# Kernel optimization log

Measured on AMD Instinct MI355X. Metric: run time of the kernel, lower is better.

Reference implementation:

```python
import jax, jax.numpy as jnp
from jax import lax
import numpy as np

D_MODEL = 1024
BATCH = 4
SEQ = 8192
DEPTH = 4

GRID_W = 64
CTX_LEN = 256
N_MIXERS = 4
D_FF = -(-8 * D_MODEL // (3 * 256)) * 256
DEEPNORM_ALPHA = (2 * DEPTH) ** 0.25
DEEPNORM_BETA = (8 * DEPTH) ** -0.25
LN_EPS = 1e-5
RMS_EPS = 1e-6
ROPE_BASE = 10000.0
CHUNK = 64
NEG_INF = -1e30

RET_HEADS = 4
RET_DK = D_MODEL // RET_HEADS
RET_DV = 2 * RET_DK
NA_HEADS = 16
NA_DH = D_MODEL // NA_HEADS
NA_WIN_ROWS = 8
NA_WIN_COLS = 16
NA_QBLOCK_W = 16
NA_BAND_W = NA_QBLOCK_W + NA_WIN_COLS
MLA_HEADS = 16
MLA_NOPE = 64
MLA_ROPE = 32
MLA_V = 64
MLA_Q_LORA = 512
MLA_KV_LORA = 256
MLA_QBLOCK = 128
HG_EXPAND = 128
HG_HEADS = D_MODEL // HG_EXPAND
HG_DI = D_MODEL // HG_HEADS
HG_FDIM = HG_HEADS * HG_EXPAND


def layer_norm(x, g, b):
    xf = x.astype(jnp.float32)
    xc = xf - jnp.mean(xf, -1, keepdims=True)
    var = jnp.mean(xc * xc, -1, keepdims=True)
    return (xc * lax.rsqrt(var + LN_EPS) * g.astype(jnp.float32) + b.astype(jnp.float32)).astype(x.dtype)


def rms_norm(x, g=None):
    xf = x.astype(jnp.float32)
    y = xf * lax.rsqrt(jnp.mean(xf * xf, -1, keepdims=True) + RMS_EPS)
    if g is not None:
        y = y * g.astype(jnp.float32)
    return y.astype(x.dtype)


def modulate(h, shift, scale):
    return h * (1 + scale) + shift


def axial_rope(n_tokens, rot_dim):
    t = jnp.arange(n_tokens)
    rows = (t // GRID_W).astype(jnp.float32)
    cols = (t % GRID_W).astype(jnp.float32)
    n_freq = rot_dim // 4
    inv = ROPE_BASE ** (-jnp.arange(n_freq, dtype=jnp.float32) / n_freq)
    ang = jnp.concatenate([rows[:, None] * inv, cols[:, None] * inv], -1)
    return jnp.cos(ang)[:, None, :], jnp.sin(ang)[:, None, :]


def apply_rope(x, cos, sin):
    x1, x2 = jnp.split(x.astype(jnp.float32), 2, axis=-1)
    return jnp.concatenate([x1 * cos - x2 * sin, x1 * sin + x2 * cos], -1).astype(x.dtype)


def chunk_gla(q, k, v, log_f, s0):
    B, H, L, dk = q.shape
    dv = v.shape[-1]
    n = L // CHUNK

    def to_chunks(a):
        return a.astype(jnp.float32).reshape(B, H, n, CHUNK, a.shape[-1]).transpose(2, 0, 1, 3, 4)

    mask = jnp.tril(jnp.ones((CHUNK, CHUNK), bool))

    def step(S, inp):
        qi, ki, vi, gi = inp
        b = jnp.cumsum(gi, axis=-2)
        b_last = b[..., -1:, :]
        q_d = qi * jnp.exp(b)
        att = jnp.where(mask, jnp.einsum('bhtk,bhsk->bhts', q_d, ki * jnp.exp(-b)), 0.0)
        o = jnp.einsum('bhts,bhsv->bhtv', att, vi) + jnp.einsum('bhtk,bhkv->bhtv', q_d, S)
        S_new = jnp.exp(b_last[..., 0, :])[..., None] * S + jnp.einsum('bhsk,bhsv->bhkv', ki * jnp.exp(b_last - b), vi)
        return S_new, o

    S_fin, oc = lax.scan(step, s0, (to_chunks(q), to_chunks(k), to_chunks(v), to_chunks(log_f)))
    return oc.transpose(1, 2, 0, 3, 4).reshape(B, H, L, dv), S_fin


def bidirectional_scan(ctx_terms, lat_terms):
    qc, kcf, kcb, vc, gcf, gcb = ctx_terms
    ql, klf, klb, vl, glf, glb = lat_terms
    B, H, _, dk = qc.shape
    s0 = jnp.zeros((B, H, dk, vc.shape[-1]), jnp.float32)
    flip = lambda t: jnp.flip(t, axis=2)
    o_cf, s_cf = chunk_gla(qc, kcf, vc, gcf, s0)
    o_cb, s_cb = chunk_gla(flip(qc), flip(kcb), flip(vc), flip(gcb), s0)
    o_lf, _ = chunk_gla(ql, klf, vl, glf, s_cf)
    o_lb, _ = chunk_gla(flip(ql), flip(klb), flip(vl), flip(glb), s_cb)
    return o_cf + flip(o_cb), o_lf + flip(o_lb)


def retention_mixer(a_ctx, a_lat, w_in, decay_param, w_out, want_ctx):
    B, L, _ = a_lat.shape
    hk, hv = RET_HEADS * RET_DK, RET_HEADS * RET_DV
    log_gamma = -jnp.exp(decay_param.astype(jnp.float32))

    def project(a, rope):
        n = a.shape[1]
        q, k, v, g = jnp.split(a @ w_in, [hk, 2 * hk, 2 * hk + hv], axis=-1)
        q = q.reshape(B, n, RET_HEADS, RET_DK)
        k = k.reshape(B, n, RET_HEADS, RET_DK)
        if rope is not None:
            q, k = apply_rope(q, *rope), apply_rope(k, *rope)
        k = k * RET_DK ** -0.5
        v = v.reshape(B, n, RET_HEADS, RET_DV)
        decay = lambda lg: jnp.broadcast_to(lg[None, :, None, None], (B, RET_HEADS, n, RET_DK))
        qh, kh, vh = (t.transpose(0, 2, 1, 3) for t in (q, k, v))
        return (qh, kh, kh, vh, decay(log_gamma[0]), decay(log_gamma[1])), g

    ctx_terms, g_ctx = project(a_ctx, None)
    lat_terms, g_lat = project(a_lat, axial_rope(L, RET_DK))
    o_ctx, o_lat = bidirectional_scan(ctx_terms, lat_terms)

    def readout(o, g):
        n = o.shape[2]
        y = rms_norm(o).transpose(0, 2, 1, 3).reshape(B, n, hv).astype(g.dtype)
        return (jax.nn.silu(g) * y) @ w_out

    return (readout(o_ctx, g_ctx) if want_ctx else None), readout(o_lat, g_lat)


def neighbourhood_mixer(a_ctx, a_lat, w_qkv, rpb, w_out, want_ctx):
    B, L, _ = a_lat.shape
    Lc = a_ctx.shape[1]
    rows = L // GRID_W
    wr = min(NA_WIN_ROWS, rows)
    scale = NA_DH ** -0.5
    q, k, v = jnp.split(a_lat @ w_qkv, 3, axis=-1)
    grid = lambda t: t.reshape(B, rows, GRID_W, NA_HEADS, NA_DH)
    q, k, v = grid(q * scale), grid(k), grid(v)
    qc, kc, vc = (t.reshape(B, Lc, NA_HEADS, NA_DH) for t in jnp.split(a_ctx @ w_qkv, 3, axis=-1))

    n_cb = GRID_W // NA_QBLOCK_W
    band0 = np.clip(np.arange(n_cb) * NA_QBLOCK_W - NA_WIN_COLS // 2, 0, GRID_W - NA_BAND_W)
    kcol = band0[:, None] + np.arange(NA_BAND_W)
    qcol = np.arange(GRID_W).reshape(n_cb, NA_QBLOCK_W)
    wstart = np.clip(qcol - NA_WIN_COLS // 2, 0, GRID_W - NA_WIN_COLS)
    kc3 = kcol[:, None, :]
    col_ok = (kc3 >= wstart[..., None]) & (kc3 < wstart[..., None] + NA_WIN_COLS)
    c_idx = np.clip(kc3 - qcol[..., None] + NA_WIN_COLS - 1, 0, 2 * NA_WIN_COLS - 2)

    def row(r):
        rs = jnp.clip(r - wr // 2, 0, rows - wr)
        qr = lax.dynamic_index_in_dim(q, r, axis=1, keepdims=False).reshape(B, n_cb, NA_QBLOCK_W, NA_HEADS, NA_DH)
        kb = lax.dynamic_slice_in_dim(k, rs, wr, axis=1)[:, :, kcol]
        vb = lax.dynamic_slice_in_dim(v, rs, wr, axis=1)[:, :, kcol]
        r_idx = rs + jnp.arange(wr) - r + NA_WIN_ROWS - 1
        bias = rpb[:, r_idx[None, None, :, None], c_idx[:, :, None, :]]
        s_lat = jnp.einsum('bnqhd,brnkhd->bhnqrk', qr, kb).astype(jnp.float32) + bias[None].astype(jnp.float32)
        s_lat = jnp.where(col_ok[:, :, None, :], s_lat, NEG_INF).reshape(B, NA_HEADS, n_cb, NA_QBLOCK_W, wr * NA_BAND_W)
        s_ctx = jnp.einsum('bnqhd,bchd->bhnqc', qr, kc).astype(jnp.float32)
        p = jax.nn.softmax(jnp.concatenate([s_lat, s_ctx], -1), -1).astype(v.dtype)
        p_lat = p[..., :wr * NA_BAND_W].reshape(B, NA_HEADS, n_cb, NA_QBLOCK_W, wr, NA_BAND_W)
        o = jnp.einsum('bhnqrk,brnkhd->bnqhd', p_lat, vb) + jnp.einsum('bhnqc,bchd->bnqhd', p[..., wr * NA_BAND_W:], vc)
        return o.reshape(B, GRID_W, NA_HEADS * NA_DH)

    o_lat = lax.map(row, jnp.arange(rows)).transpose(1, 0, 2, 3).reshape(B, L, NA_HEADS * NA_DH)
    y_ctx = None
    if want_ctx:
        s = jnp.einsum('bqhd,bkhd->bhqk', qc * scale, kc).astype(jnp.float32)
        p = jax.nn.softmax(s, -1).astype(vc.dtype)
        y_ctx = jnp.einsum('bhqk,bkhd->bqhd', p, vc).reshape(B, Lc, NA_HEADS * NA_DH) @ w_out
    return y_ctx, o_lat @ w_out


def mla_mixer(a_ctx, a_lat, w_down, q_norm, kv_norm, w_uq, w_ukv, w_out, want_ctx):
    B, L, _ = a_lat.shape
    scale = (MLA_NOPE + MLA_ROPE) ** -0.5

    def project(a, rope):
        n = a.shape[1]
        cq, ckv, kr = jnp.split(a @ w_down, [MLA_Q_LORA, MLA_Q_LORA + MLA_KV_LORA], axis=-1)
        q = (rms_norm(cq, q_norm) @ w_uq).reshape(B, n, MLA_HEADS, MLA_NOPE + MLA_ROPE)
        kv = (rms_norm(ckv, kv_norm) @ w_ukv).reshape(B, n, MLA_HEADS, MLA_NOPE + MLA_V)
        q_nope, q_rope = jnp.split(q, [MLA_NOPE], axis=-1)
        k_nope, v = jnp.split(kv, [MLA_NOPE], axis=-1)
        kr = kr[:, :, None, :]
        if rope is not None:
            q_rope, kr = apply_rope(q_rope, *rope), apply_rope(kr, *rope)
        q = jnp.concatenate([q_nope, q_rope], -1) * scale
        k = jnp.concatenate([k_nope, jnp.broadcast_to(kr, (B, n, MLA_HEADS, MLA_ROPE))], -1)
        return q, k, v

    qc, kc, vc = project(a_ctx, None)
    ql, kl, vl = project(a_lat, axial_rope(L, MLA_ROPE))
    k_all = jnp.concatenate([kc, kl], axis=1)
    v_all = jnp.concatenate([vc, vl], axis=1)

    def attend(qb, keys, vals):
        s = jnp.einsum('bqhd,bkhd->bhqk', qb, keys).astype(jnp.float32)
        p = jax.nn.softmax(s, -1).astype(vals.dtype)
        return jnp.einsum('bhqk,bkhd->bqhd', p, vals)

    nb = L // MLA_QBLOCK
    qblocks = ql.reshape(B, nb, MLA_QBLOCK, MLA_HEADS, MLA_NOPE + MLA_ROPE).transpose(1, 0, 2, 3, 4)
    o = lax.map(lambda qb: attend(qb, k_all, v_all), qblocks)
    o_lat = o.transpose(1, 0, 2, 3, 4).reshape(B, L, MLA_HEADS * MLA_V)
    y_ctx = attend(qc, kc, vc).reshape(B, -1, MLA_HEADS * MLA_V) @ w_out if want_ctx else None
    return y_ctx, o_lat @ w_out


def hgrn2_mixer(a_ctx, a_lat, w_in, lower_bounds, norm_g, w_out, layer_idx, want_ctx):
    B = a_lat.shape[0]
    lb_soft = jax.nn.softmax(lower_bounds.astype(jnp.float32), axis=0)
    lb = (jnp.cumsum(lb_soft, axis=0) - lb_soft[0])[layer_idx]

    def project(a):
        n = a.shape[1]
        q, f_f, f_b, i, g = jnp.split(a @ w_in, [HG_FDIM, 2 * HG_FDIM, 3 * HG_FDIM, 3 * HG_FDIM + HG_HEADS * HG_DI], axis=-1)
        heads = lambda t, d: t.reshape(B, n, HG_HEADS, d).transpose(0, 2, 1, 3)
        q = heads(jax.nn.silu(q), HG_EXPAND) * HG_EXPAND ** -0.5

        def gate(f):
            forget = lb + (1 - lb) * jax.nn.sigmoid(f.astype(jnp.float32))
            return heads(1 - forget, HG_EXPAND), heads(jnp.log(forget), HG_EXPAND)

        kf, gf = gate(f_f)
        kb, gb = gate(f_b)
        return (q, kf, kb, heads(i, HG_DI), gf, gb), g
# ... rest of the reference not shown
```

## Files before the change

kernel.hip:

```cpp
#include <hip/hip_runtime.h>
#include <hip/hip_cooperative_groups.h>
#include <cstdio>
#include <cstdint>
namespace cg = cooperative_groups;

#define DI __device__ __forceinline__
DI int tid_() { int t = threadIdx.x; asm volatile("" : "+v"(t)); return t; }
typedef unsigned short bf16_t;
typedef short bf16x8 __attribute__((ext_vector_type(8)));
typedef short s16x4 __attribute__((ext_vector_type(4)));
typedef float f32x4 __attribute__((ext_vector_type(4)));
typedef float f32x16 __attribute__((ext_vector_type(16)));
typedef unsigned u32x4 __attribute__((ext_vector_type(4)));
typedef unsigned u32x2 __attribute__((ext_vector_type(2)));

constexpr int NTHR = 512;
constexpr int T_ALL = 33792, PB = 8448, LC = 256, LL = 8192, DM = 1024, FF = 2816;
constexpr float ALPHA = 1.681792830507429f;
constexpr float LOG2E = 1.4426950408889634f;
constexpr size_t MiB = 1048576;

struct Params {
  const float *x, *c, *ctx, *cctx, *ada_w, *ada_b, *ln_g, *ln_b, *w13, *w2;
  const float *ret_w_in, *ret_decay, *ret_w_out, *na_w_qkv, *na_rpb, *na_w_out;
// ... 568 lines not shown
    for (int e = tid; e < 465; e += NTHR) rl[e] = p.na_rpb[h * 465 + e];
    u32x4 rw[9];
#pragma unroll 1
    for (int j = 0; j < 16; ++j) {
      int ln = lane, tt = tid; asm volatile("" : "+v"(ln), "+v"(tt)); const int gg = ln >> 4, ll = ln & 15;
      const int r0 = qtr * 32 + 2 * j, rs0 = clampi(r0 - 4, 0, 120), r = r0 + (w >> 2), n = w & 3, rs = clampi(r - 4, 0, 120), dr = rs - rs0, band0 = clampi(16 * n - 8, 0, 32);
      const int qpos = LC + r * 64 + n * 16 + ll;
#pragma unroll
      for (int i = 0; i < 9; ++i) { const int e = tt + NTHR * i; rw[i] = *(const u32x4*)(kbase + (size_t)(rs0 * 64 + (e >> 3)) * 1024 + (e & 7) * 8); }
      __syncthreads();
#pragma unroll
      for (int i = 0; i < 9; ++i) { const int e = tt + NTHR * i; *(u32x4*)(W + (e >> 3) * NWK + (e & 7) * 8) = rw[i]; }
      __syncthreads();
      const bf16_t* qp = Q + (tokbase + qpos) * 1024 + h * 64 + gg * 8;
      const bf16x8 q0 = *(const bf16x8*)qp, q1 = *(const bf16x8*)(qp + 32);
      f32x4 S[32];
#pragma unroll
      for (int kt = 0; kt < 32; ++kt) {
        f32x4 s;
        if (kt < 16) {
          const bf16_t* kp = W + ((dr + (kt >> 1)) * 64 + band0 + 16 * (kt & 1) + ll) * NWK + gg * 8;
          s = mfma16(*(const bf16x8*)kp, q0, (f32x4){0.f, 0.f, 0.f, 0.f}); s = mfma16(*(const bf16x8*)(kp + 32), q1, s);
          const int qcol = 16 * n + ll, wstart = clampi(qcol - 8, 0, 48); const float* bp = rl + (rs + (kt >> 1) - r + 7) * 31;
#pragma unroll
          for (int rr = 0; rr < 4; ++rr) { const int kcol = band0 + 16 * (kt & 1) + 4 * gg + rr; const bool ok = kcol >= wstart && kcol < wstart + 16;
            s[rr] = ok ? (s[rr] + bp[clampi(kcol - qcol + 15, 0, 30)]) * LOG2E : -1e30f; }
        } else {
          const bf16_t* kp = Kc + (16 * (kt - 16) + ll) * NKC + gg * 8;
          s = mfma16(*(const bf16x8*)kp, q0, (f32x4){0.f, 0.f, 0.f, 0.f}); s = mfma16(*(const bf16x8*)(kp + 32), q1, s);
          s = s * LOG2E;
        }
        S[kt] = s;
        if ((kt & 7) == 7) asm volatile("" ::: "memory");
      }
      float mx = S[0][0];
#pragma unroll
      for (int kt = 0; kt < 32; ++kt) mx = fmaxf(fmaxf(fmaxf(mx, S[kt][0]), fmaxf(S[kt][1], S[kt][2])), S[kt][3]);
      mx = fmaxf(mx, __shfl_xor(mx, 16)); mx = fmaxf(mx, __shfl_xor(mx, 32));
      float ls = 0.f;
#pragma unroll
      for (int kt = 0; kt < 32; ++kt)
#pragma unroll
        for (int rr = 0; rr < 4; ++rr) { S[kt][rr] = __builtin_amdgcn_exp2f(S[kt][rr] - mx); ls += S[kt][rr]; }
      ls += __shfl_xor(ls, 16); ls += __shfl_xor(ls, 32);
      bf16x8 pf[16];
#pragma unroll
      for (int kk = 0; kk < 16; ++kk) pf[kk] = pack8(S[2 * kk][0], S[2 * kk][1], S[2 * kk][2], S[2 * kk][3], S[2 * kk + 1][0], S[2 * kk + 1][1], S[2 * kk + 1][2], S[2 * kk + 1][3]);
#pragma unroll
      for (int i = 0; i < 9; ++i) { const int e = tt + NTHR * i, d = e / 72, pc = e - d * 72; rw[i] = *(const u32x4*)(vbase + (size_t)d * PB + rs0 * 64 + pc * 8); }
      __syncthreads();
#pragma unroll
      for (int i = 0; i < 9; ++i) { const int e = tt + NTHR * i, d = e / 72, pc = e - d * 72; *(u32x4*)(W + d * NWV + pc * 8) = rw[i]; }
      __syncthreads();
      f32x4 O[4];
#pragma unroll
      for (int dt = 0; dt < 4; ++dt) O[dt] = (f32x4){0.f, 0.f, 0.f, 0.f};
#pragma unroll
      for (int kk = 0; kk < 16; ++kk) {
        if (kk < 8) {
#pragma unroll
          for (int dt = 0; dt < 4; ++dt) { const bf16_t* vp = W + (dt * 16 + ll) * NWV + (dr + kk) * 64 + band0 + 4 * gg; const bf16x8 vf = cat44(*(const s16x4*)vp, *(const s16x4*)(vp + 16)); O[dt] = mfma16(vf, pf[kk], O[dt]); }
        } else {
#pragma unroll
          for (int dt = 0; dt < 4; ++dt) { const bf16_t* vp = Vc + (dt * 16 + ll) * NVC + 32 * (kk - 8) + 4 * gg; const bf16x8 vf = cat44(*(const s16x4*)vp, *(const s16x4*)(vp + 16)); O[dt] = mfma16(vf, pf[kk], O[dt]); }
        }
        if ((kk & 3) == 3) asm volatile("" ::: "memory");
      }
      const float inv = 1.f / ls; bf16_t* op = o + (tokbase + qpos) * 1024 + h * 64 + 4 * gg;
#pragma unroll
      for (int dt = 0; dt < 4; ++dt) st4bf(op + 16 * dt, O[dt] * inv);
    }
    if (w < 4) na_ctx_wave(Q, o, Kc, Vc, b, h, qtr * 4 + w, lane);
  }
}

template <int DK> struct ScanLds { static constexpr int QLD = DK + 8, TLD = 72;
  static constexpr int OFF_QD = 0, OFF_KD = OFF_QD + 64 * QLD * 2, OFF_VT = OFF_KD + 64 * QLD * 2, OFF_ATT = OFF_VT + 64 * TLD * 2, OFF_ST = OFF_ATT + 64 * TLD * 2, OFF_EB = OFF_ST + 64 * QLD * 2, OFF_QS = OFF_EB + DK * 4, TOTAL = OFF_QS + 8 * DK * 4; };
DI int scan_pos(int dir, int i, int tl) { if (dir == 0) return i * 64 + tl; return i < 4 ? 255 - (i * 64 + tl) : 8447 - ((i - 4) * 64 + tl); }
DI bf16x8 gather8(const bf16_t* p, int stride) {
  const unsigned a0 = p[0], a1 = p[stride], a2 = p[2 * stride], a3 = p[3 * stride], a4 = p[4 * stride], a5 = p[5 * stride], a6 = p[6 * stride], a7 = p[7 * stride];
  u32x4 r; r.x = a0 | (a1 << 16); r.y = a2 | (a3 << 16); r.z = a4 | (a5 << 16); r.w = a6 | (a7 << 16); return __builtin_bit_cast(bf16x8, r);
}

template <int DK, bool HG>
DI void scan_phase(const Params& p, char* lds) {
  typedef ScanLds<DK> L;
  bf16_t* Qd = (bf16_t*)(lds + L::OFF_QD); bf16_t* Kd = (bf16_t*)(lds + L::OFF_KD); bf16_t* Vt = (bf16_t*)(lds + L::OFF_VT);
  bf16_t* Att = (bf16_t*)(lds + L::OFF_ATT); bf16_t* St = (bf16_t*)(lds + L::OFF_ST); float* eb = (float*)(lds + L::OFF_EB); float* qs = (float*)(lds + L::OFF_QS);
  constexpr int QLD = L::QLD, TLD = L::TLD, KT = DK / 16 / 8;
  const int tid = tid_(), lane = tid & 63, w = tid >> 6, g4 = lane >> 4, l16 = lane & 15;
  const int nitems = HG ? 128 : 256;
  const float* lbv = (const float*)(p.ws + OFF_LBV);
  for (int item = blockIdx.x; item < nitems; item += gridDim.x) {
    int b, h, sl, dir; if (HG) { sl = item & 1; h = (item >> 1) & 7; b = (item >> 4) & 3; dir = item >> 6; } else { sl = item & 7; h = (item >> 3) & 3; b = (item >> 5) & 3; dir = item >> 7; }
    const size_t tokbase = (size_t)b * PB;
    const bf16_t *qsrc, *ksrc, *vsrc; int ldq, ldv; bf16_t *octx, *olat; int ldo;
    if (HG) { const bf16_t* ph = (const bf16_t*)(p.ws + H_P); qsrc = ph + h * 128; ksrc = ph + 1024 + dir * 1024 + h * 128; vsrc = ph + 3072 + h * 128 + sl * 64; ldq = 5120; ldv = 5120; ldo = 1024;
      octx = (bf16_t*)(p.ws + (dir ? OFF_W0 : OFF_A)) + tokbase * 1024 + h * 128 + sl * 64; olat = octx + (size_t)LC * 1024; }
    else { const bf16_t* qk = (const bf16_t*)(p.ws + R_QK); qsrc = qk + h * 256; ksrc = qk + 1024 + h * 256; vsrc = (const bf16_t*)(p.ws + R_V) + h * 512 + sl * 64; ldq = 2048; ldv = 2048; ldo = 2048;
      if (dir == 0) { octx = (bf16_t*)(p.ws + R_O) + tokbase * 2048 + h * 512 + sl * 64; olat = octx + (size_t)LC * 2048; }
      else { octx = (bf16_t*)(p.ws + OFF_HCTX) + (size_t)b * LC * 2048 + h * 512 + sl * 64; olat = (bf16_t*)p.out + (size_t)b * LL * 2048 + h * 512 + sl * 64; } }
    float lg = 0.f; if (!HG) lg = -__expf(p.ret_decay[dir * 4 + h]);
    float lb0 = 0.f, lb1 = 0.f; if (HG) { lb0 = lbv[h * 128 + 2 * (tid & 63)]; lb1 = lbv[h * 128 + 2 * (tid & 63) + 1]; }
    f32x4 sacc[KT][4];
#pragma unroll
    for (int a = 0; a < KT; ++a)
#pragma unroll
      for (int v = 0; v < 4; ++v) sacc[a][v] = (f32x4){0.f, 0.f, 0.f, 0.f};
    u32x4 rq[4], rk[4], rvv; unsigned rf[8], rqq[8]; float bl[16], qv[16], kv[16];
    const int vtl = tid & 63, vvc = tid >> 6;
    auto issue = [&](int i) {
      if (HG) { const int kp = tid & 63, seg = tid >> 6;
#pragma unroll
        for (int j = 0; j < 8; ++j) { const size_t row = tokbase + scan_pos(dir, i, seg * 8 + j); rf[j] = *(const unsigned*)(ksrc + row * ldq + 2 * kp); rqq[j] = *(const unsigned*)(qsrc + row * ldq + 2 * kp); } }
      else {
#pragma unroll
        for (int it = 0; it < 4; ++it) { const int e = tid + NTHR * it, tl = e >> 5, kc = e & 31; const size_t row = tokbase + scan_pos(dir, i, tl); rq[it] = *(const u32x4*)(qsrc + row * ldq + kc * 8); rk[it] = *(const u32x4*)(ksrc + row * ldq + kc * 8); } }
      { const size_t row = tokbase + scan_pos(dir, i, vtl); rvv = *(const u32x4*)(vsrc + row * ldv + vvc * 8); }
    };
    auto prep = [&]() {
      const int kp = tid & 63, seg = tid >> 6; float run0 = 1.f, run1 = 1.f;
#pragma unroll
      for (int j = 0; j < 8; ++j) { const float f0 = bflo(rf[j]), f1 = bfhi(rf[j]); qv[2 * j] = bflo(rqq[j]); qv[2 * j + 1] = bfhi(rqq[j]);
        const float s0 = __builtin_amdgcn_rcpf(1.f + __expf(-f0)), s1 = __builtin_amdgcn_rcpf(1.f + __expf(-f1)); const float g0 = lb0 + (1.f - lb0) * s0, g1 = lb1 + (1.f - lb1) * s1;
        kv[2 * j] = 1.f - g0; kv[2 * j + 1] = 1.f - g1; run0 *= g0; run1 *= g1; bl[2 * j] = run0; bl[2 * j + 1] = run1; }
      qs[seg * DK + 2 * kp] = run0; qs[seg * DK + 2 * kp + 1] = run1;
    };
    __syncthreads();
    issue(0); if (HG) prep();
    __syncthreads();
    for (int i = 0; i < 132; ++i) {
      if (HG) { const int kp = tid & 63, seg = tid >> 6; float off0 = 1.f, off1 = 1.f;
#pragma unroll
        for (int q = 0; q < 7; ++q) if (q < seg) { off0 *= qs[q * DK + 2 * kp]; off1 *= qs[q * DK + 2 * kp + 1]; }
        if (seg == 7) { eb[2 * kp] = off0 * bl[14]; eb[2 * kp + 1] = off1 * bl[15]; }
#pragma unroll
        for (int j = 0; j < 8; ++j) { const int tl = seg * 8 + j; const float p0 = bl[2 * j] * off0, p1 = bl[2 * j + 1] * off1;
          *(unsigned*)(Qd + tl * QLD + 2 * kp) = pk2(qv[2 * j] * p0, qv[2 * j + 1] * p1);
          *(unsigned*)(Kd + tl * QLD + 2 * kp) = pk2(kv[2 * j] * __builtin_amdgcn_rcpf(p0), kv[2 * j + 1] * __builtin_amdgcn_rcpf(p1)); } }
      else {
        if (tid < DK) eb[tid] = __expf(64.f * lg);
#pragma unroll
        for (int it = 0; it < 4; ++it) { const int e = tid + NTHR * it, tl = e >> 5, kc = e & 31; const u32x4 qr = rq[it], kr = rk[it];
          const float eq = __expf((float)(tl + 1) * lg), ek = __expf(-(float)(tl + 1) * lg);
          u32x4 qo, ko; qo.x = pk2(bflo(qr.x) * eq, bfhi(qr.x) * eq); qo.y = pk2(bflo(qr.y) * eq, bfhi(qr.y) * eq); qo.z = pk2(bflo(qr.z) * eq, bfhi(qr.z) * eq); qo.w = pk2(bflo(qr.w) * eq, bfhi(qr.w) * eq);
          ko.x = pk2(bflo(kr.x) * ek, bfhi(kr.x) * ek); ko.y = pk2(bflo(kr.y) * ek, bfhi(kr.y) * ek); ko.z = pk2(bflo(kr.z) * ek, bfhi(kr.z) * ek); ko.w = pk2(bflo(kr.w) * ek, bfhi(kr.w) * ek);
          *(u32x4*)(Qd + tl * QLD + kc * 8) = qo; *(u32x4*)(Kd + tl * QLD + kc * 8) = ko; } }
      { bf16_t* vt = Vt + (vvc * 8) * TLD + vtl; const u32x4 vr = rvv;
        vt[0] = (bf16_t)(vr.x & 0xffff); vt[TLD] = (bf16_t)(vr.x >> 16); vt[2 * TLD] = (bf16_t)(vr.y & 0xffff); vt[3 * TLD] = (bf16_t)(vr.y >> 16);
        vt[4 * TLD] = (bf16_t)(vr.z & 0xffff); vt[5 * TLD] = (bf16_t)(vr.z >> 16); vt[6 * TLD] = (bf16_t)(vr.w & 0xffff); vt[7 * TLD] = (bf16_t)(vr.w >> 16); }
#pragma unroll
      for (int a = 0; a < KT; ++a) { const int ki = w * KT + a;
#pragma unroll
        for (int vi = 0; vi < 4; ++vi) st4bf(St + (16 * vi + l16) * QLD + 16 * ki + 4 * g4, sacc[a][vi]); }
      __syncthreads();
      if (i + 1 < 132) issue(i + 1);
#pragma unroll
      for (int u = 0; u < 2; ++u) { const int id = 2 * w + u, ti = id >> 2, si = id & 3; f32x4 d = (f32x4){0.f, 0.f, 0.f, 0.f};
        if (si <= ti) {
#pragma unroll
          for (int ks = 0; ks < DK / 32; ++ks) { const bf16x8 kf = *(const bf16x8*)(Kd + (16 * si + l16) * QLD + ks * 32 + g4 * 8), qf = *(const bf16x8*)(Qd + (16 * ti + l16) * QLD + ks * 32 + g4 * 8); d = mfma16(kf, qf, d); } }
        const int t = 16 * ti + l16, s0 = 16 * si + 4 * g4;
#pragma unroll
        for (int rr = 0; rr < 4; ++rr) if (s0 + rr > t) d[rr] = 0.f;
        st4bf(Att + t * TLD + s0, d); }
      __syncthreads();
#pragma unroll
      for (int u = 0; u < 2; ++u) { const int id = 2 * w + u, vi = id >> 2, ti = id & 3; f32x4 d = (f32x4){0.f, 0.f, 0.f, 0.f};
#pragma unroll
        for (int ks = 0; ks < 2; ++ks) { const bf16x8 xf = *(const bf16x8*)(Vt + (16 * vi + l16) * TLD + ks * 32 + g4 * 8), yf = *(const bf16x8*)(Att + (16 * ti + l16) * TLD + ks * 32 + g4 * 8); d = mfma16(xf, yf, d); }
#pragma unroll
        for (int ks = 0; ks < DK / 32; ++ks) { const bf16x8 xf = *(const bf16x8*)(St + (16 * vi + l16) * QLD + ks * 32 + g4 * 8), yf = *(const bf16x8*)(Qd + (16 * ti + l16) * QLD + ks * 32 + g4 * 8); d = mfma16(xf, yf, d); }
        const int pos = scan_pos(dir, i, 16 * ti + l16); bf16_t* op = (pos < LC ? octx + (size_t)pos * ldo : olat + (size_t)(pos - LC) * ldo) + 16 * vi + 4 * g4;
        st4bf(op, d); }
#pragma unroll
      for (int a = 0; a < KT; ++a) { const int ki = w * KT + a;
#pragma unroll
        for (int ks = 0; ks < 2; ++ks) { const bf16x8 xf = gather8(Kd + (ks * 32 + g4 * 8) * QLD + 16 * ki + l16, QLD);
#pragma unroll
          for (int vi = 0; vi < 4; ++vi) { const bf16x8 yf = *(const bf16x8*)(Vt + (16 * vi + l16) * TLD + ks * 32 + g4 * 8); sacc[a][vi] = mfma16(xf, yf, sacc[a][vi]); } }
        const f32x4 e4 = *(const f32x4*)(eb + 16 * ki + 4 * g4);
#pragma unroll
        for (int vi = 0; vi < 4; ++vi) sacc[a][vi] = sacc[a][vi] * e4; }
      if (HG && i + 1 < 132) prep();
      __syncthreads();
    }
  }
}

DI float bsum2(unsigned a, unsigned b, float& lo, float& hi) { lo = bflo(a) + bflo(b); hi = bfhi(a) + bfhi(b); return lo * lo + hi * hi; }
DI void ret_readout_phase(const Params& p) {
  bf16_t* O = (bf16_t*)(p.ws + R_O); const bf16_t* G = (const bf16_t*)(p.ws + R_QK);
  const int tid = threadIdx.x, lane = tid & 63, gw = blockIdx.x * 8 + (tid >> 6), nw = gridDim.x * 8;
  for (int t = gw; t < T_ALL; t += nw) {
    const int b = t / PB, pp = t - b * PB;
    const bf16_t* ob = (pp < LC ? (const bf16_t*)(p.ws + OFF_HCTX) + (size_t)(b * LC + pp) * 2048 : (const bf16_t*)p.out + (size_t)(b * LL + pp - LC) * 2048) + lane * 32;
    bf16_t* op = O + (size_t)t * 2048 + lane * 32; const bf16_t* gp = G + (size_t)t * 2048 + lane * 32;
    float ov[32]; u32x4 gv[4]; float sq = 0.f;
#pragma unroll
    for (int i = 0; i < 4; ++i) { const u32x4 x = *(const u32x4*)(op + i * 8), y = *(const u32x4*)(ob + i * 8); gv[i] = *(const u32x4*)(gp + i * 8);
      sq += bsum2(x.x, y.x, ov[8 * i], ov[8 * i + 1]) + bsum2(x.y, y.y, ov[8 * i + 2], ov[8 * i + 3]) + bsum2(x.z, y.z, ov[8 * i + 4], ov[8 * i + 5]) + bsum2(x.w, y.w, ov[8 * i + 6], ov[8 * i + 7]); }
    sq += __shfl_xor(sq, 1); sq += __shfl_xor(sq, 2); sq += __shfl_xor(sq, 4); sq += __shfl_xor(sq, 8);
    const float rstd = rsqrtf(sq * (1.f / 512.f) + 1e-6f);
#pragma unroll
    for (int i = 0; i < 4; ++i) { u32x4 r;
      r.x = pk2(siluf(bflo(gv[i].x)) * ov[8 * i] * rstd, siluf(bfhi(gv[i].x)) * ov[8 * i + 1] * rstd); r.y = pk2(siluf(bflo(gv[i].y)) * ov[8 * i + 2] * rstd, siluf(bfhi(gv[i].y)) * ov[8 * i + 3] * rstd);
      r.z = pk2(siluf(bflo(gv[i].z)) * ov[8 * i + 4] * rstd, siluf(bfhi(gv[i].z)) * ov[8 * i + 5] * rstd); r.w = pk2(siluf(bflo(gv[i].w)) * ov[8 * i + 6] * rstd, siluf(bfhi(gv[i].w)) * ov[8 * i + 7] * rstd);
      *(u32x4*)(op + i * 8) = r; }
  }
}
DI void hg_readout_phase(const Params& p) {
  bf16_t* O = (bf16_t*)(p.ws + OFF_A); const bf16_t* OB = (const bf16_t*)(p.ws + OFF_W0); const bf16_t* ph = (const bf16_t*)(p.ws + H_P);
  const int tid = threadIdx.x, lane = tid & 63, gw = blockIdx.x * 8 + (tid >> 6), nw = gridDim.x * 8;
  for (int t = gw; t < T_ALL; t += nw) {
    bf16_t* op = O + (size_t)t * 1024 + lane * 16; const bf16_t* ob = OB + (size_t)t * 1024 + lane * 16; const bf16_t* gp = ph + (size_t)t * 5120 + 4096 + lane * 16; const float* ng = p.hg_norm_g + (lane & 7) * 16;
    float ov[16]; u32x4 gv[2]; float sq = 0.f;
#pragma unroll
    for (int i = 0; i < 2; ++i) { const u32x4 x = *(const u32x4*)(op + i * 8), y = *(const u32x4*)(ob + i * 8); gv[i] = *(const u32x4*)(gp + i * 8);
      sq += bsum2(x.x, y.x, ov[8 * i], ov[8 * i + 1]) + bsum2(x.y, y.y, ov[8 * i + 2], ov[8 * i + 3]) + bsum2(x.z, y.z, ov[8 * i + 4], ov[8 * i + 5]) + bsum2(x.w, y.w, ov[8 * i + 6], ov[8 * i + 7]); }
    sq += __shfl_xor(sq, 1); sq += __shfl_xor(sq, 2); sq += __shfl_xor(sq, 4);
    const float rstd = rsqrtf(sq * (1.f / 128.f) + 1e-6f);
#pragma unroll
    for (int i = 0; i < 2; ++i) { u32x4 r; const float* n8 = ng + i * 8;
      r.x = pk2(siluf(bflo(gv[i].x)) * ov[8 * i] * rstd * n8[0], siluf(bfhi(gv[i].x)) * ov[8 * i + 1] * rstd * n8[1]); r.y = pk2(siluf(bflo(gv[i].y)) * ov[8 * i + 2] * rstd * n8[2], siluf(bfhi(gv[i].y)) * ov[8 * i + 3] * rstd * n8[3]);
      r.z = pk2(siluf(bflo(gv[i].z)) * ov[8 * i + 4] * rstd * n8[4], siluf(bfhi(gv[i].z)) * ov[8 * i + 5] * rstd * n8[5]); r.w = pk2(siluf(bflo(gv[i].w)) * ov[8 * i + 6] * rstd * n8[6], siluf(bfhi(gv[i].w)) * ov[8 * i + 7] * rstd * n8[7]);
      *(u32x4*)(op + i * 8) = r; }
  }
}

#define XB_TMO      128
#define XB_XCNT(j)  (256  + 64 * (j))
#define XB_XSUB(j)  (1280 + 64 * (j))
#define XB_XGEN(j)  (2304 + 64 * (j))
#define XB_TOP      3328
#define XB_TOPGEN   3392
#define XCD_BAR_WORDS 3456
#define XB_SPIN_CAP (1u << 23)
#define LAS PG8_LAS

__device__ __forceinline__ unsigned xb_ld(unsigned* p)              { return __hip_atomic_load(p, __ATOMIC_RELAXED, __HIP_MEMORY_SCOPE_AGENT); }
__device__ __forceinline__ unsigned xb_add(unsigned* p, unsigned v) { return __hip_atomic_fetch_add(p, v, __ATOMIC_RELAXED, __HIP_MEMORY_SCOPE_AGENT); }
__device__ __forceinline__ unsigned xb_xcc_id() { return (unsigned)__builtin_amdgcn_s_getreg((3 << 11) | 20) & 0xFu; }
#define XB_SPIN(cond, bar) do { unsigned _sp = 0; while (cond) { __builtin_amdgcn_s_sleep(1); \
    if ((++_sp & 255u) == 0u) { if (xb_ld(&(bar)[XB_TMO])) break; if (_sp > XB_SPIN_CAP) { atomicAdd(&(bar)[XB_TMO], 1u); break; } } } } while (0)

struct XcdBarrier {
    unsigned* bar; unsigned x;
    volatile LAS unsigned* st;
};

__device__ __forceinline__ XcdBarrier xcd_barrier_post(unsigned* bar, volatile LAS unsigned* st) {
    XcdBarrier b; b.bar = bar; b.x = xb_xcc_id(); b.st = st;
    if (threadIdx.x == 0) (void)xb_add(&bar[XB_XCNT(b.x)], 1u);
    return b;
}
__device__ __forceinline__ void xcd_barrier_complete(unsigned* bar, unsigned x, unsigned& nloc, unsigned& nx) {
    const unsigned G = gridDim.x * gridDim.y * gridDim.z;
    unsigned sum, cnt, mine, sp = 0u;
    for (;;) {
        sum = 0u; cnt = 0u; mine = 0u;
#pragma unroll
        for (unsigned j = 0; j < 16; ++j) { const unsigned c = xb_ld(&bar[XB_XCNT(j)]); sum += c; cnt += (c > 0u) ? 1u : 0u; mine = (j == x) ? c : mine; }
        if (sum == G) break;
        __builtin_amdgcn_s_sleep(1);
        if ((++sp & 255u) == 0u) { if (xb_ld(&bar[XB_TMO])) break; if (sp > XB_SPIN_CAP) { atomicAdd(&bar[XB_TMO], 1u); break; } }
    }
    nloc = mine > 0u ? mine : 1u; nx = cnt > 0u ? cnt : 1u;
}

__device__ __forceinline__ void xcd_barrier(const XcdBarrier& b) {
    asm volatile("s_waitcnt vmcnt(0)" ::: "memory");
    __syncthreads();
    if (threadIdx.x == 0) {
        unsigned* bar = b.bar;
        __builtin_amdgcn_s_waitcnt(0);
        unsigned nloc = b.st[0], nx = b.st[1];
        if (nloc == 0u) { xcd_barrier_complete(bar, b.x, nloc, nx); b.st[0] = nloc; b.st[1] = nx; }
        const unsigned old = xb_add(&bar[XB_XSUB(b.x)], 1u);
        const unsigned gen = old / nloc;
        if (old + 1u == (gen + 1u) * nloc) {
            __builtin_amdgcn_fence(__ATOMIC_RELEASE, "agent");
            asm volatile("s_waitcnt vmcnt(0)" ::: "memory");
            const unsigned og = xb_add(&bar[XB_TOP], 1u);
            const unsigned tg = og / nx;
            if (og + 1u == (tg + 1u) * nx) xb_add(&bar[XB_TOPGEN], 1u);
            else XB_SPIN(xb_ld(&bar[XB_TOPGEN]) == tg, bar);
            __builtin_amdgcn_fence(__ATOMIC_ACQUIRE, "agent");
            xb_add(&bar[XB_XGEN(b.x)], 1u);
            asm volatile("s_waitcnt vmcnt(0)" ::: "memory");
        } else {
            XB_SPIN(xb_ld(&bar[XB_XGEN(b.x)]) == gen, bar);
            __builtin_amdgcn_fence(__ATOMIC_ACQUIRE, "agent");
            asm volatile("s_waitcnt vmcnt(0)" ::: "memory");
        }
    }
    __syncthreads();
}

constexpr int LDS_BYTES0 = ScanLds<256>::TOTAL > pg8::STAGE_BYTES ? ScanLds<256>::TOTAL : pg8::STAGE_BYTES;
constexpr int LDS_BYTES = LDS_BYTES0 > NA_LDS ? LDS_BYTES0 : NA_LDS;
static_assert(LDS_BYTES <= 163840, "LDS");
static_assert(LDS_BYTES >= (256 + 128) * LDT * 2 && LDS_BYTES >= 3 * 64 * (KLD + VLD) * 2 && LDS_BYTES >= (5120 + 8 * 5 * 64) * 4, "LDS phases");

DI void ffn_and_ln(const Params& p, const XcdBarrier& xb, char* lds, int layer, const bf16_t* w13, const bf16_t* w2) {
  const float* mods = (const float*)(p.ws + OFF_MODS); float* hctx = (float*)(p.ws + OFF_HCTX); bf16_t* a = (bf16_t*)(p.ws + OFF_A); bf16_t* U = (bf16_t*)(p.ws + F_U);
  { EpiSwiglu e{U}; big_gemm(a, w13, T_ALL, 5632, 1024, e, lds, layer == 3); }
  xcd_barrier(xb);
  { EpiResid e{p.out, hctx, p.out, hctx, mods + (size_t)layer * 5 * 6144 + 5 * 1024, (const float2*)(p.ws + OFF_LNS), p.ln_g + (size_t)(layer * 2) * 1024, p.ln_b + (size_t)(layer * 2) * 1024}; big_gemm(U, w2, T_ALL, 1024, FF, e, lds, layer == 3); }
  xcd_barrier(xb);
  ln_phase(p, layer, 1, layer < 3 ? layer + 1 : 3, 0, layer == 3);
  xcd_barrier(xb);
}

__global__ void __launch_bounds__(NTHR) mega(Params p) {
  __shared__ __attribute__((aligned(16))) char lds[LDS_BYTES];
  cg::grid_group grid = cg::this_grid();
  __shared__ uint4 xb_words;
  if (threadIdx.x == 0) xb_words = make_uint4(0u, 0u, 0u, 0u);
  __syncthreads();
  const XcdBarrier xb = xcd_barrier_post((unsigned*)(p.ws + OFF_BAR), (volatile LAS unsigned*)&xb_words);
  float* ldsf = (float*)lds;
  const float* mods = (const float*)(p.ws + OFF_MODS); float* hctx = (float*)(p.ws + OFF_HCTX); bf16_t* a = (bf16_t*)(p.ws + OFF_A);
  const float2* tabR = (const float2*)(p.ws + OFF_TABR); const float2* tabM = (const float2*)(p.ws + OFF_TABM); float* rs = (float*)(p.ws + OFF_RS);
  ada_phase(p, ldsf);
  tables_phase(p);
  convert_w<2>(p.ret_w_in, 6144, 1024, (bf16_t*)(p.ws + W0_RETIN), 6144, nullptr, ldsf);
  convert_w<0>(p.ret_w_out, 1024, 2048, (bf16_t*)(p.ws + W0_RETOUT), 1024, nullptr, ldsf);
  convert_w<1>(p.w13, 5632, 1024, (bf16_t*)(p.ws + W0_W13), 5632, nullptr, ldsf);
  convert_w<0>(p.w2, 1024, FF, (bf16_t*)(p.ws + W0_W2), 1024, nullptr, ldsf);
  grid.sync();
  modulate_phase(p, p.x, p.ctx, 0);
  xcd_barrier(xb);
  { const bf16_t* wi = (const bf16_t*)(p.ws + W0_RETIN);
    { EpiRetQK e{(bf16_t*)(p.ws + R_QK), tabR}; big_gemm(a, wi, T_ALL, 2048, 1024, e, lds); }
    { EpiStore e{(bf16_t*)(p.ws + R_V), (bf16_t*)(p.ws + R_V), 1 << 30, 2048, 2048, 1.f}; big_gemm(a, wi + (size_t)2048 * 1024, T_ALL, 2048, 1024, e, lds); }
    xcd_barrier(xb);
    scan_phase<256, false>(p, lds);
    xcd_barrier(xb);
    { EpiStore e{(bf16_t*)(p.ws + R_QK), (bf16_t*)(p.ws + R_QK), 1 << 30, 2048, 2048, 1.f}; big_gemm(a, wi + (size_t)4096 * 1024, T_ALL, 2048, 1024, e, lds); }
    xcd_barrier(xb);
    ret_readout_phase(p);
    xcd_barrier(xb);
    { EpiResid e{p.x, p.ctx, p.out, hctx, mods + 2 * 1024, nullptr, nullptr, nullptr}; big_gemm((const bf16_t*)(p.ws + R_O), (const bf16_t*)(p.ws + W0_RETOUT), T_ALL, 1024, 2048, e, lds); }
    xcd_barrier(xb);
    ln_phase(p, 0, 0, 0, 3, false);
    convert_w<0>(p.na_w_qkv, 3072, 1024, (bf16_t*)(p.ws + W1_QKV), 3072, nullptr, ldsf);
    convert_w<0>(p.na_w_out, 1024, 1024, (bf16_t*)(p.ws + W1_OUT), 1024, nullptr, ldsf);
    convert_w<1>(p.w13 + (size_t)1 * 1024 * 5632, 5632, 1024, (bf16_t*)(p.ws + W1_W13), 5632, nullptr, ldsf);
    convert_w<0>(p.w2 + (size_t)1 * FF * 1024, 1024, FF, (bf16_t*)(p.ws + W1_W2), 1024, nullptr, ldsf);
    convert_w<5>(p.mla_w_down, 800, 1024, (bf16_t*)(p.ws + W2_DOWN), 1024, nullptr, ldsf);
    convert_w<3>(p.mla_w_uq, 1536, 512, (bf16_t*)(p.ws + W2_UQ), 1536, p.mla_q_norm, ldsf);
    convert_w<4>(p.mla_w_ukv, 2048, 256, (bf16_t*)(p.ws + W2_UKV), 2048, p.mla_kv_norm, ldsf);
    convert_w<0>(p.mla_w_out, 1024, 1024, (bf16_t*)(p.ws + W2_OUT), 1024, nullptr, ldsf);
    convert_w<1>(p.w13 + (size_t)2 * 1024 * 5632, 5632, 1024, (bf16_t*)(p.ws + W2_W13), 5632, nullptr, ldsf);
    convert_w<0>(p.w2 + (size_t)2 * FF * 1024, 1024, FF, (bf16_t*)(p.ws + W2_W2), 1024, nullptr, ldsf);
    convert_w<0>(p.hg_w_in, 5120, 1024, (bf16_t*)(p.ws + W3_IN), 5120, nullptr, ldsf);
    convert_w<0>(p.hg_w_out, 1024, 1024, (bf16_t*)(p.ws + W3_OUT), 1024, nullptr, ldsf);
    convert_w<1>(p.w13 + (size_t)3 * 1024 * 5632, 5632, 1024, (bf16_t*)(p.ws + W3_W13), 5632, nullptr, ldsf);
    convert_w<0>(p.w2 + (size_t)3 * FF * 1024, 1024, FF, (bf16_t*)(p.ws + W3_W2), 1024, nullptr, ldsf);
    xcd_barrier(xb);
    ffn_and_ln(p, xb, lds, 0, (const bf16_t*)(p.ws + W0_W13), (const bf16_t*)(p.ws + W0_W2));
  }
  { const bf16_t* wq = (const bf16_t*)(p.ws + W1_QKV);
    { EpiStore e{(bf16_t*)(p.ws + N_Q), (bf16_t*)(p.ws + N_K), 1024, 1024, 1024, 0.125f}; big_gemm(a, wq, T_ALL, 2048, 1024, e, lds); }
    { GemmArgs g{a, 1024, wq + (size_t)2048 * 1024, 1024, T_ALL, 1024, 1024}; EpiVT e{(bf16_t*)(p.ws + N_VT), nullptr}; gemm_phase<true>(g, e, lds); }
    xcd_barrier(xb);
    na_attn_phase(p, lds);
    xcd_barrier(xb);
    { EpiResid e{p.out, hctx, p.out, hctx, mods + (size_t)1 * 5 * 6144 + 2 * 1024, (const float2*)(p.ws + OFF_LNS), p.ln_g + (size_t)(0 * 2 + 1) * 1024, p.ln_b + (size_t)(0 * 2 + 1) * 1024}; big_gemm(a, (const bf16_t*)(p.ws + W1_OUT), T_ALL, 1024, 1024, e, lds); }
    xcd_barrier(xb);
    ln_phase(p, 1, 0, 1, 3, false);
    xcd_barrier(xb);
    ffn_and_ln(p, xb, lds, 1, (const bf16_t*)(p.ws + W1_W13), (const bf16_t*)(p.ws + W1_W2));
  }
  { const bf16_t* d0 = (const bf16_t*)(p.ws + M_D0);
    { EpiStore e{(bf16_t*)(p.ws + M_D0), (bf16_t*)(p.ws + M_D0), 1 << 30, 1024, 1024, 1.f}; big_gemm(a, (const bf16_t*)(p.ws + W2_DOWN), T_ALL, 1024, 1024, e, lds); }
    xcd_barrier(xb);
    mla_stats_phase(p);
    xcd_barrier(xb);
    { GemmArgs g{d0, 1024, (const bf16_t*)(p.ws + W2_UQ), 512, T_ALL, 1536, 512}; EpiMlaQ e{(bf16_t*)(p.ws + M_Q), rs, tabM}; gemm_phase<false>(g, e, lds); }
    { GemmArgs g{d0 + 512, 1024, (const bf16_t*)(p.ws + W2_UKV), 256, T_ALL, 1024, 256}; EpiMlaK e{(bf16_t*)(p.ws + M_K), rs}; gemm_phase<false>(g, e, lds); }
    { GemmArgs g{d0 + 512, 1024, (const bf16_t*)(p.ws + W2_UKV) + (size_t)1024 * 256, 256, T_ALL, 1024, 256}; EpiVT e{(bf16_t*)(p.ws + M_VT), rs}; gemm_phase<true>(g, e, lds); }
    xcd_barrier(xb);
    mla_attn_phase(p, lds);
    xcd_barrier(xb);
    { EpiResid e{p.out, hctx, p.out, hctx, mods + (size_t)2 * 5 * 6144 + 2 * 1024, (const float2*)(p.ws + OFF_LNS), p.ln_g + (size_t)(1 * 2 + 1) * 1024, p.ln_b + (size_t)(1 * 2 + 1) * 1024}; big_gemm(a, (const bf16_t*)(p.ws + W2_OUT), T_ALL, 1024, 1024, e, lds); }
    xcd_barrier(xb);
    ln_phase(p, 2, 0, 2, 3, false);
    xcd_barrier(xb);
    ffn_and_ln(p, xb, lds, 2, (const bf16_t*)(p.ws + W2_W13), (const bf16_t*)(p.ws + W2_W2));
  }
  { { EpiHg e{(bf16_t*)(p.ws + H_P)}; big_gemm(a, (const bf16_t*)(p.ws + W3_IN), T_ALL, 5120, 1024, e, lds); }
    xcd_barrier(xb);
    scan_phase<128, true>(p, lds);
    xcd_barrier(xb);
    hg_readout_phase(p);
    xcd_barrier(xb);
    { EpiResid e{p.out, hctx, p.out, hctx, mods + (size_t)3 * 5 * 6144 + 2 * 1024, (const float2*)(p.ws + OFF_LNS), p.ln_g + (size_t)(2 * 2 + 1) * 1024, p.ln_b + (size_t)(2 * 2 + 1) * 1024}; big_gemm(a, (const bf16_t*)(p.ws + W3_OUT), T_ALL, 1024, 1024, e, lds, 1); }
    xcd_barrier(xb);
    ln_phase(p, 3, 0, 3, 3, false);
    xcd_barrier(xb);
    ffn_and_ln(p, xb, lds, 3, (const bf16_t*)(p.ws + W3_W13), (const bf16_t*)(p.ws + W3_W2));
  }
}

extern "C" void kernel_launch(void* const* d_in, const int* in_sizes, int n_in, void* d_out, int out_size, void* d_ws, size_t ws_size, hipStream_t stream) {
  static int grid_blocks = 0;
  if (!grid_blocks) {
    int dev = 0, cus = 0, per_cu = 0;
    (void)hipGetDevice(&dev);
    (void)hipDeviceGetAttribute(&cus, hipDeviceAttributeMultiprocessorCount, dev);
    (void)hipOccupancyMaxActiveBlocksPerMultiprocessor(&per_cu, mega, NTHR, 0);
    if (per_cu != 1) per_cu = 1;
    grid_blocks = cus * per_cu;
  }
  if (ws_size < WS_NEED) { fprintf(stderr, "workspace too small: %zu\n", ws_size); return; }
  Params p{};
  const float** f = (const float**)&p;
  for (int i = 0; i < 26; ++i) f[i] = (const float*)d_in[i];
  p.out = (float*)d_out; p.ws = (char*)d_ws;
  (void)hipMemsetAsync((char*)d_ws + OFF_BAR, 0, XCD_BAR_WORDS * 4, stream);
  void* args[] = {&p};
  hipError_t e = hipLaunchCooperativeKernel((void*)mega, dim3(grid_blocks), dim3(NTHR), args, 0, stream);
  if (e != hipSuccess) fprintf(stderr, "cooperative launch failed: %s (grid %d)\n", hipGetErrorString(e), grid_blocks);
}
```

Baseline: 8.992 ms.

## Split HGRN2 scan value slices finer and hoist MFMA fragments in scan

The HGRN2 scan now splits each head's value dimension into four 32-wide slices instead of two 64-wide ones, doubling the work items to 256 so more blocks take part. Items are remapped so that each XCD handles a contiguous group of head/batch/direction items, which is meant to improve L2 locality. The intra-chunk attention, output and state-update MFMA loops now load their shared fragments once into registers, pinned with empty asm, and reuse them instead of reloading from LDS per tile. The finer split repeats the K/Q decay preparation per slice and raises register pressure, and threads that own no V columns sit idle during the V load.

```diff
diff --git a/kernel.hip b/kernel.hip
--- a/kernel.hip
+++ b/kernel.hip
@@ -674,31 +674,38 @@
   u32x4 r; r.x = a0 | (a1 << 16); r.y = a2 | (a3 << 16); r.z = a4 | (a5 << 16); r.w = a6 | (a7 << 16); return __builtin_bit_cast(bf16x8, r);
 }
 
-template <int DK, bool HG>
+template <int N> DI void pin_frags(bf16x8 (&f)[N]) {
+  if constexpr (N == 8) asm volatile("" : "+v"(f[0]), "+v"(f[1]), "+v"(f[2]), "+v"(f[3]), "+v"(f[4]), "+v"(f[5]), "+v"(f[6]), "+v"(f[7]));
+  else if constexpr (N == 4) asm volatile("" : "+v"(f[0]), "+v"(f[1]), "+v"(f[2]), "+v"(f[3]));
+  else if constexpr (N == 2) asm volatile("" : "+v"(f[0]), "+v"(f[1]));
+}
+template <int DK, bool HG, int DVS>
 DI void scan_phase(const Params& p, char* lds) {
   typedef ScanLds<DK> L;
   bf16_t* Qd = (bf16_t*)(lds + L::OFF_QD); bf16_t* Kd = (bf16_t*)(lds + L::OFF_KD); bf16_t* Vt = (bf16_t*)(lds + L::OFF_VT);
   bf16_t* Att = (bf16_t*)(lds + L::OFF_ATT); bf16_t* St = (bf16_t*)(lds + L::OFF_ST); float* eb = (float*)(lds + L::OFF_EB); float* qs = (float*)(lds + L::OFF_QS);
   constexpr int QLD = L::QLD, TLD = L::TLD, KT = DK / 16 / 8;
   const int tid = tid_(), lane = tid & 63, w = tid >> 6, g4 = lane >> 4, l16 = lane & 15;
-  const int nitems = HG ? 128 : 256;
+  const int nitems = 256; constexpr int NVI = DVS / 16, NTO = NVI * 4 / 8;
   const float* lbv = (const float*)(p.ws + OFF_LBV);
   for (int item = blockIdx.x; item < nitems; item += gridDim.x) {
-    int b, h, sl, dir; if (HG) { sl = item & 1; h = (item >> 1) & 7; b = (item >> 4) & 3; dir = item >> 6; } else { sl = item & 7; h = (item >> 3) & 3; b = (item >> 5) & 3; dir = item >> 7; }
+    const int xcd = item & 7, yy = item >> 3; int b, h, sl, dir;
+    if (HG) { const int grp = xcd * 8 + (yy >> 2); sl = yy & 3; h = grp & 7; b = (grp >> 3) & 3; dir = grp >> 5; }
+    else { const int grp = xcd * 4 + (yy >> 3); sl = yy & 7; h = grp & 3; b = (grp >> 2) & 3; dir = grp >> 4; }
     const size_t tokbase = (size_t)b * PB;
     const bf16_t *qsrc, *ksrc, *vsrc; int ldq, ldv; bf16_t *octx, *olat; int ldo;
-    if (HG) { const bf16_t* ph = (const bf16_t*)(p.ws + H_P); qsrc = ph + h * 128; ksrc = ph + 1024 + dir * 1024 + h * 128; vsrc = ph + 3072 + h * 128 + sl * 64; ldq = 5120; ldv = 5120; ldo = 1024;
-      octx = (bf16_t*)(p.ws + (dir ? OFF_W0 : OFF_A)) + tokbase * 1024 + h * 128 + sl * 64; olat = octx + (size_t)LC * 1024; }
+    if (HG) { const bf16_t* ph = (const bf16_t*)(p.ws + H_P); qsrc = ph + h * 128; ksrc = ph + 1024 + dir * 1024 + h * 128; vsrc = ph + 3072 + h * 128 + sl * DVS; ldq = 5120; ldv = 5120; ldo = 1024;
+      octx = (bf16_t*)(p.ws + (dir ? OFF_W0 : OFF_A)) + tokbase * 1024 + h * 128 + sl * DVS; olat = octx + (size_t)LC * 1024; }
     else { const bf16_t* qk = (const bf16_t*)(p.ws + R_QK); qsrc = qk + h * 256; ksrc = qk + 1024 + h * 256; vsrc = (const bf16_t*)(p.ws + R_V) + h * 512 + sl * 64; ldq = 2048; ldv = 2048; ldo = 2048;
       if (dir == 0) { octx = (bf16_t*)(p.ws + R_O) + tokbase * 2048 + h * 512 + sl * 64; olat = octx + (size_t)LC * 2048; }
       else { octx = (bf16_t*)(p.ws + OFF_HCTX) + (size_t)b * LC * 2048 + h * 512 + sl * 64; olat = (bf16_t*)p.out + (size_t)b * LL * 2048 + h * 512 + sl * 64; } }
     float lg = 0.f; if (!HG) lg = -__expf(p.ret_decay[dir * 4 + h]);
     float lb0 = 0.f, lb1 = 0.f; if (HG) { lb0 = lbv[h * 128 + 2 * (tid & 63)]; lb1 = lbv[h * 128 + 2 * (tid & 63) + 1]; }
-    f32x4 sacc[KT][4];
+    f32x4 sacc[KT][NVI];
 #pragma unroll
     for (int a = 0; a < KT; ++a)
 #pragma unroll
-      for (int v = 0; v < 4; ++v) sacc[a][v] = (f32x4){0.f, 0.f, 0.f, 0.f};
+      for (int v = 0; v < NVI; ++v) sacc[a][v] = (f32x4){0.f, 0.f, 0.f, 0.f};
     u32x4 rq[4], rk[4], rvv; unsigned rf[8], rqq[8]; float bl[16], qv[16], kv[16];
     const int vtl = tid & 63, vvc = tid >> 6;
     auto issue = [&](int i) {
@@ -708,7 +715,7 @@
       else {
 #pragma unroll
         for (int it = 0; it < 4; ++it) { const int e = tid + NTHR * it, tl = e >> 5, kc = e & 31; const size_t row = tokbase + scan_pos(dir, i, tl); rq[it] = *(const u32x4*)(qsrc + row * ldq + kc * 8); rk[it] = *(const u32x4*)(ksrc + row * ldq + kc * 8); } }
-      { const size_t row = tokbase + scan_pos(dir, i, vtl); rvv = *(const u32x4*)(vsrc + row * ldv + vvc * 8); }
+      if (vvc < DVS / 8) { const size_t row = tokbase + scan_pos(dir, i, vtl); rvv = *(const u32x4*)(vsrc + row * ldv + vvc * 8); }
     };
     auto prep = [&]() {
       const int kp = tid & 63, seg = tid >> 6; float run0 = 1.f, run1 = 1.f;
@@ -738,42 +745,69 @@
           u32x4 qo, ko; qo.x = pk2(bflo(qr.x) * eq, bfhi(qr.x) * eq); qo.y = pk2(bflo(qr.y) * eq, bfhi(qr.y) * eq); qo.z = pk2(bflo(qr.z) * eq, bfhi(qr.z) * eq); qo.w = pk2(bflo(qr.w) * eq, bfhi(qr.w) * eq);
           ko.x = pk2(bflo(kr.x) * ek, bfhi(kr.x) * ek); ko.y = pk2(bflo(kr.y) * ek, bfhi(kr.y) * ek); ko.z = pk2(bflo(kr.z) * ek, bfhi(kr.z) * ek); ko.w = pk2(bflo(kr.w) * ek, bfhi(kr.w) * ek);
           *(u32x4*)(Qd + tl * QLD + kc * 8) = qo; *(u32x4*)(Kd + tl * QLD + kc * 8) = ko; } }
-      { bf16_t* vt = Vt + (vvc * 8) * TLD + vtl; const u32x4 vr = rvv;
+      if (vvc < DVS / 8) { bf16_t* vt = Vt + (vvc * 8) * TLD + vtl; const u32x4 vr = rvv;
         vt[0] = (bf16_t)(vr.x & 0xffff); vt[TLD] = (bf16_t)(vr.x >> 16); vt[2 * TLD] = (bf16_t)(vr.y & 0xffff); vt[3 * TLD] = (bf16_t)(vr.y >> 16);
         vt[4 * TLD] = (bf16_t)(vr.z & 0xffff); vt[5 * TLD] = (bf16_t)(vr.z >> 16); vt[6 * TLD] = (bf16_t)(vr.w & 0xffff); vt[7 * TLD] = (bf16_t)(vr.w >> 16); }
 #pragma unroll
       for (int a = 0; a < KT; ++a) { const int ki = w * KT + a;
 #pragma unroll
-        for (int vi = 0; vi < 4; ++vi) st4bf(St + (16 * vi + l16) * QLD + 16 * ki + 4 * g4, sacc[a][vi]); }
+        for (int vi = 0; vi < NVI; ++vi) st4bf(St + (16 * vi + l16) * QLD + 16 * ki + 4 * g4, sacc[a][vi]); }
       __syncthreads();
       if (i + 1 < 132) issue(i + 1);
-#pragma unroll
-      for (int u = 0; u < 2; ++u) { const int id = 2 * w + u, ti = id >> 2, si = id & 3; f32x4 d = (f32x4){0.f, 0.f, 0.f, 0.f};
-        if (si <= ti) {
-#pragma unroll
-          for (int ks = 0; ks < DK / 32; ++ks) { const bf16x8 kf = *(const bf16x8*)(Kd + (16 * si + l16) * QLD + ks * 32 + g4 * 8), qf = *(const bf16x8*)(Qd + (16 * ti + l16) * QLD + ks * 32 + g4 * 8); d = mfma16(kf, qf, d); } }
-        const int t = 16 * ti + l16, s0 = 16 * si + 4 * g4;
-#pragma unroll
-        for (int rr = 0; rr < 4; ++rr) if (s0 + rr > t) d[rr] = 0.f;
-        st4bf(Att + t * TLD + s0, d); }
+      { const int ti = w >> 1;
+        bf16x8 qf[DK / 32];
+#pragma unroll
+        for (int ks = 0; ks < DK / 32; ++ks) qf[ks] = *(const bf16x8*)(Qd + (16 * ti + l16) * QLD + ks * 32 + g4 * 8);
+#pragma unroll
+        for (int u = 0; u < 2; ++u) { const int si = (2 * w + u) & 3; f32x4 d = (f32x4){0.f, 0.f, 0.f, 0.f};
+          if (si <= ti) { bf16x8 kf[DK / 32];
+#pragma unroll
+            for (int ks = 0; ks < DK / 32; ++ks) kf[ks] = *(const bf16x8*)(Kd + (16 * si + l16) * QLD + ks * 32 + g4 * 8);
+            pin_frags(kf);
+#pragma unroll
+            for (int ks = 0; ks < DK / 32; ++ks) d = mfma16(kf[ks], qf[ks], d); }
+          const int t = 16 * ti + l16, s0 = 16 * si + 4 * g4;
+#pragma unroll
+          for (int rr = 0; rr < 4; ++rr) if (s0 + rr > t) d[rr] = 0.f;
+          st4bf(Att + t * TLD + s0, d); } }
       __syncthreads();
-#pragma unroll
-      for (int u = 0; u < 2; ++u) { const int id = 2 * w + u, vi = id >> 2, ti = id & 3; f32x4 d = (f32x4){0.f, 0.f, 0.f, 0.f};
-#pragma unroll
-        for (int ks = 0; ks < 2; ++ks) { const bf16x8 xf = *(const bf16x8*)(Vt + (16 * vi + l16) * TLD + ks * 32 + g4 * 8), yf = *(const bf16x8*)(Att + (16 * ti + l16) * TLD + ks * 32 + g4 * 8); d = mfma16(xf, yf, d); }
-#pragma unroll
-        for (int ks = 0; ks < DK / 32; ++ks) { const bf16x8 xf = *(const bf16x8*)(St + (16 * vi + l16) * QLD + ks * 32 + g4 * 8), yf = *(const bf16x8*)(Qd + (16 * ti + l16) * QLD + ks * 32 + g4 * 8); d = mfma16(xf, yf, d); }
-        const int pos = scan_pos(dir, i, 16 * ti + l16); bf16_t* op = (pos < LC ? octx + (size_t)pos * ldo : olat + (size_t)(pos - LC) * ldo) + 16 * vi + 4 * g4;
-        st4bf(op, d); }
-#pragma unroll
-      for (int a = 0; a < KT; ++a) { const int ki = w * KT + a;
-#pragma unroll
-        for (int ks = 0; ks < 2; ++ks) { const bf16x8 xf = gather8(Kd + (ks * 32 + g4 * 8) * QLD + 16 * ki + l16, QLD);
-#pragma unroll
-          for (int vi = 0; vi < 4; ++vi) { const bf16x8 yf = *(const bf16x8*)(Vt + (16 * vi + l16) * TLD + ks * 32 + g4 * 8); sacc[a][vi] = mfma16(xf, yf, sacc[a][vi]); } }
-        const f32x4 e4 = *(const f32x4*)(eb + 16 * ki + 4 * g4);
-#pragma unroll
-        for (int vi = 0; vi < 4; ++vi) sacc[a][vi] = sacc[a][vi] * e4; }
+      { const int vi = (NTO * w) >> 2;
+        bf16x8 xv[2], xs[DK / 32];
+#pragma unroll
+        for (int ks = 0; ks < 2; ++ks) xv[ks] = *(const bf16x8*)(Vt + (16 * vi + l16) * TLD + ks * 32 + g4 * 8);
+#pragma unroll
+        for (int ks = 0; ks < DK / 32; ++ks) xs[ks] = *(const bf16x8*)(St + (16 * vi + l16) * QLD + ks * 32 + g4 * 8);
+        pin_frags(xv); pin_frags(xs);
+#pragma unroll
+        for (int u = 0; u < NTO; ++u) { const int ti = (NTO * w + u) & 3; bf16x8 ya[2], yq[DK / 32];
+#pragma unroll
+          for (int ks = 0; ks < 2; ++ks) ya[ks] = *(const bf16x8*)(Att + (16 * ti + l16) * TLD + ks * 32 + g4 * 8);
+#pragma unroll
+          for (int ks = 0; ks < DK / 32; ++ks) yq[ks] = *(const bf16x8*)(Qd + (16 * ti + l16) * QLD + ks * 32 + g4 * 8);
+          pin_frags(ya); pin_frags(yq);
+          f32x4 d = (f32x4){0.f, 0.f, 0.f, 0.f};
+#pragma unroll
+          for (int ks = 0; ks < 2; ++ks) d = mfma16(xv[ks], ya[ks], d);
+#pragma unroll
+          for (int ks = 0; ks < DK / 32; ++ks) d = mfma16(xs[ks], yq[ks], d);
+          const int pos = scan_pos(dir, i, 16 * ti + l16); bf16_t* op = (pos < LC ? octx + (size_t)pos * ldo : olat + (size_t)(pos - LC) * ldo) + 16 * vi + 4 * g4;
+          st4bf(op, d); } }
+      { bf16x8 yv[NVI][2];
+#pragma unroll
+        for (int vi = 0; vi < NVI; ++vi)
+#pragma unroll
+          for (int ks = 0; ks < 2; ++ks) yv[vi][ks] = *(const bf16x8*)(Vt + (16 * vi + l16) * TLD + ks * 32 + g4 * 8);
+#pragma unroll
+        for (int a = 0; a < KT; ++a) { const int ki = w * KT + a; bf16x8 xf[2];
+#pragma unroll
+          for (int ks = 0; ks < 2; ++ks) xf[ks] = gather8(Kd + (ks * 32 + g4 * 8) * QLD + 16 * ki + l16, QLD);
+#pragma unroll
+          for (int ks = 0; ks < 2; ++ks)
+#pragma unroll
+            for (int vi = 0; vi < NVI; ++vi) sacc[a][vi] = mfma16(xf[ks], yv[vi][ks], sacc[a][vi]);
+          const f32x4 e4 = *(const f32x4*)(eb + 16 * ki + 4 * g4);
+#pragma unroll
+          for (int vi = 0; vi < NVI; ++vi) sacc[a][vi] = sacc[a][vi] * e4; } }
       if (HG && i + 1 < 132) prep();
       __syncthreads();
     }
@@ -927,7 +961,7 @@
     { EpiRetQK e{(bf16_t*)(p.ws + R_QK), tabR}; big_gemm(a, wi, T_ALL, 2048, 1024, e, lds); }
     { EpiStore e{(bf16_t*)(p.ws + R_V), (bf16_t*)(p.ws + R_V), 1 << 30, 2048, 2048, 1.f}; big_gemm(a, wi + (size_t)2048 * 1024, T_ALL, 2048, 1024, e, lds); }
     xcd_barrier(xb);
-    scan_phase<256, false>(p, lds);
+    scan_phase<256, false, 64>(p, lds);
     xcd_barrier(xb);
     { EpiStore e{(bf16_t*)(p.ws + R_QK), (bf16_t*)(p.ws + R_QK), 1 << 30, 2048, 2048, 1.f}; big_gemm(a, wi + (size_t)4096 * 1024, T_ALL, 2048, 1024, e, lds); }
     xcd_barrier(xb);
@@ -984,7 +1018,7 @@
   }
   { { EpiHg e{(bf16_t*)(p.ws + H_P)}; big_gemm(a, (const bf16_t*)(p.ws + W3_IN), T_ALL, 5120, 1024, e, lds); }
     xcd_barrier(xb);
-    scan_phase<128, true>(p, lds);
+    scan_phase<128, true, 32>(p, lds);
     xcd_barrier(xb);
     hg_readout_phase(p);
     xcd_barrier(xb);
```

Result: no change. 8.818 ms (-1.9%).
